# Performance work log

Hardware: AMD Instinct MI355X
Metric: run time of the kernel (lower is better)

The kernel has to match this reference:

```python
"""One layer of a hybrid autoregressive decoder trunk (Hymba-style parallel head groups).

Inputs:
  x          (BATCH, SEQ, D_MODEL) float32  residual stream
  p          (DEPTH, BATCH, SEQ, 256) float32 per-layer input embeddings
  positions  (BATCH, SEQ) int32 absolute token positions (used by rotary)
  plus all learned parameters (leading DEPTH axis).
Output: (BATCH, SEQ, D_MODEL).

Per layer (DeepNorm post-norm):
  h   = x @ W_in  -> [q | k | v | conv_a | conv_gate]
  att = sliding-window GQA (window 128, per-head sinks, partial rotary) on q,k,v
  cnv = Conformer conv group: GLU -> causal depthwise conv(31) -> LayerNorm -> swish
  x   = LN1(alpha * x + concat(att, cnv) @ W_out)
  r   = alpha * x + PEER(x)
  x   = LN2(r + sigmoid(r @ W_gate) * (p[i] @ W_ple))
"""
import jax, jax.numpy as jnp
from jax import lax

D_MODEL = 1024
BATCH = 16
SEQ = 2048
DEPTH = 1

N_Q_HEADS = 8
N_KV_HEADS = 2
HEAD_DIM = 64
ATTN_WIDTH = N_Q_HEADS * HEAD_DIM
KV_WIDTH = N_KV_HEADS * HEAD_DIM
WINDOW = 128
BLOCK = 128
ROPE_THETA = 500000.0
ROPE_DIM = HEAD_DIM // 4
CONV_WIDTH = D_MODEL - ATTN_WIDTH
CONV_WIDTH_K = 31
MIX_WIDTH = ATTN_WIDTH + CONV_WIDTH
IN_WIDTH = ATTN_WIDTH + 2 * KV_WIDTH + 2 * CONV_WIDTH
PEER_HEADS = 8
N_KEYS = 128
N_EXPERTS = N_KEYS * N_KEYS
PEER_QUERY_DIM = 256
PEER_HALF = PEER_QUERY_DIM // 2
PEER_TOPK = 16
PEER_CHUNK = 128
PLE_DIM = 256
DEEPNORM_ALPHA = (2 * DEPTH) ** 0.25
DEEPNORM_BETA = (8 * DEPTH) ** -0.25
LN_EPS = 1e-5
NEG_INF = -1e30


def layer_norm(x, g, b):
    xf = x.astype(jnp.float32)
    mu = jnp.mean(xf, axis=-1, keepdims=True)
    var = jnp.mean(jnp.square(xf - mu), axis=-1, keepdims=True)
    y = (xf - mu) * lax.rsqrt(var + LN_EPS) * g.astype(jnp.float32) + b.astype(jnp.float32)
    return y.astype(x.dtype)


def partial_rotary(t, positions):
    half = ROPE_DIM // 2
    inv_freq = ROPE_THETA ** (-jnp.arange(half, dtype=jnp.float32) * (2.0 / ROPE_DIM))
    ang = positions.astype(jnp.float32)[..., None] * inv_freq
    cos = jnp.cos(ang)[:, :, None, :]
    sin = jnp.sin(ang)[:, :, None, :]
    tr = t[..., :ROPE_DIM].astype(jnp.float32)
    t1, t2 = tr[..., :half], tr[..., half:]
    rot = jnp.concatenate([t1 * cos - t2 * sin, t2 * cos + t1 * sin], axis=-1).astype(t.dtype)
    return jnp.concatenate([rot, t[..., ROPE_DIM:]], axis=-1)


def sliding_window_attention(q, k, v, sinks):
    b, s = q.shape[0], q.shape[1]
    nb = s // BLOCK
    g = N_Q_HEADS // N_KV_HEADS
    qb = q.reshape(b, nb, BLOCK, N_KV_HEADS, g, HEAD_DIM)

    def band(t):
        tp = jnp.pad(t, ((0, 0), (BLOCK, 0), (0, 0), (0, 0)))
        tp = tp.reshape(b, nb + 1, BLOCK, N_KV_HEADS, HEAD_DIM)
        return jnp.concatenate([tp[:, :-1], tp[:, 1:]], axis=2)

    kb, vb = band(k), band(v)
    scores = jnp.einsum('bnqkgd,bnskd->bnkgqs', qb, kb).astype(jnp.float32) * (HEAD_DIM ** -0.5)
    qi = jnp.arange(BLOCK)[:, None]
    si = jnp.arange(2 * BLOCK)[None, :]
    diff = qi + BLOCK - si
    blk = jnp.arange(nb)[:, None, None]
    valid = (diff >= 0) & (diff < WINDOW) & (blk * BLOCK - BLOCK + si[None] >= 0)
    scores = jnp.where(valid[None, :, None, None], scores, NEG_INF)
    sink = sinks.astype(jnp.float32).reshape(1, 1, N_KV_HEADS, g, 1, 1)
    m = jnp.maximum(jnp.max(scores, axis=-1, keepdims=True), sink)
    e = jnp.exp(scores - m)
    denom = jnp.sum(e, axis=-1, keepdims=True) + jnp.exp(sink - m)
    probs = (e / denom).astype(v.dtype)
    out = jnp.einsum('bnkgqs,bnskd->bnqkgd', probs, vb)
    return out.reshape(b, s, ATTN_WIDTH)


def conv_group(a, gate, conv_w, conv_b, ln_g, ln_b):
    h = a * jax.nn.sigmoid(gate)
    h = lax.conv_general_dilated(
        h, conv_w[:, None, :].astype(h.dtype), window_strides=(1,),
        padding=((CONV_WIDTH_K - 1, 0),),
        dimension_numbers=('NWC', 'WIO', 'NWC'),
        feature_group_count=CONV_WIDTH) + conv_b
    h = layer_norm(h, ln_g, ln_b)
    return jax.nn.silu(h)


def peer(x, w_query, sub_keys, u_table, v_table):
    b, s, d = x.shape
    t = b * s
    xt = x.reshape(t, d)
    q = (xt @ w_query).reshape(t, PEER_HEADS, 2, PEER_HALF)
    sc = jnp.einsum('thpc,hpnc->thpn', q, sub_keys).astype(jnp.float32)
    top_s, top_i = lax.top_k(sc, PEER_TOPK)
    cand = top_s[:, :, 0, :, None] + top_s[:, :, 1, None, :]
    best_s, best_c = lax.top_k(cand.reshape(t, PEER_HEADS, PEER_TOPK * PEER_TOPK), PEER_TOPK)
    i1 = jnp.take_along_axis(top_i[:, :, 0], best_c // PEER_TOPK, axis=-1)
    i2 = jnp.take_along_axis(top_i[:, :, 1], best_c % PEER_TOPK, axis=-1)
    n_chunks = t // PEER_CHUNK
    ids = (i1 * N_KEYS + i2).reshape(n_chunks, PEER_CHUNK, PEER_HEADS * PEER_TOPK)
    gates = jax.nn.softmax(best_s, axis=-1).astype(x.dtype).reshape(n_chunks, PEER_CHUNK, PEER_HEADS * PEER_TOPK)
    xc = xt.reshape(n_chunks, PEER_CHUNK, d)

    def chunk(args):
        xk, idk, gk = args
        u = jnp.take(u_table, idk, axis=0)
        h = jnp.einsum('cd,ced->ce', xk, u)
        act = jax.nn.gelu(h, approximate=False) * gk
        return jnp.einsum('ce,ced->cd', act, jnp.take(v_table, idk, axis=0))

    out = lax.map(chunk, (xc, ids, gates))
    return out.reshape(b, s, d)


def setup_inputs(seed: int = 0) -> dict:
    key = jax.random.key(seed)
    ks = jax.random.split(key, 24)
    f32 = jnp.float32
    nrm = lambda k, shape, scale: jax.random.normal(k, shape, f32) * scale
    x = jax.random.normal(ks[0], (BATCH, SEQ, D_MODEL), f32)
    p = jax.random.normal(ks[1], (DEPTH, BATCH, SEQ, PLE_DIM), f32)
    offsets = jax.random.randint(ks[2], (BATCH,), 0, 1024, dtype=jnp.int32)
    positions = (offsets[:, None] + jnp.arange(SEQ, dtype=jnp.int32)[None, :]).astype(jnp.int32)
    return {
        "x": x,
        "p": p,
        "positions": positions,
        "w_in": nrm(ks[3], (DEPTH, D_MODEL, IN_WIDTH), D_MODEL ** -0.5),
        "sinks": nrm(ks[4], (DEPTH, N_Q_HEADS), 0.5),
        "conv_w": nrm(ks[5], (DEPTH, CONV_WIDTH_K, CONV_WIDTH), CONV_WIDTH_K ** -0.5),
        "conv_b": nrm(ks[6], (DEPTH, CONV_WIDTH), 0.01),
        "conv_ln_g": 1.0 + nrm(ks[7], (DEPTH, CONV_WIDTH), 0.02),
        "conv_ln_b": nrm(ks[8], (DEPTH, CONV_WIDTH), 0.01),
        "w_out": nrm(ks[9], (DEPTH, MIX_WIDTH, D_MODEL), DEEPNORM_BETA * MIX_WIDTH ** -0.5),
        "ln1_g": 1.0 + nrm(ks[10], (DEPTH, D_MODEL), 0.02),
        "ln1_b": nrm(ks[11], (DEPTH, D_MODEL), 0.01),
        "peer_query": nrm(ks[12], (DEPTH, D_MODEL, PEER_HEADS * PEER_QUERY_DIM), D_MODEL ** -0.5),
        "peer_keys": nrm(ks[13], (DEPTH, PEER_HEADS, 2, N_KEYS, PEER_HALF), PEER_HALF ** -0.5),
        "peer_u": nrm(ks[14], (DEPTH, N_EXPERTS, D_MODEL), D_MODEL ** -0.5),
        "peer_v": nrm(ks[15], (DEPTH, N_EXPERTS, D_MODEL), DEEPNORM_BETA * PEER_HEADS ** -0.5),
        "ple_proj": nrm(ks[16], (DEPTH, PLE_DIM, D_MODEL), DEEPNORM_BETA * PLE_DIM ** -0.5),
        "ple_gate": nrm(ks[17], (DEPTH, D_MODEL, D_MODEL), D_MODEL ** -0.5),
        "ln2_g": 1.0 + nrm(ks[18], (DEPTH, D_MODEL), 0.02),
        "ln2_b": nrm(ks[19], (DEPTH, D_MODEL), 0.01),
    }


def reference(x, p, positions, w_in, sinks, conv_w, conv_b, conv_ln_g, conv_ln_b, w_out,
              ln1_g, ln1_b, peer_query, peer_keys, peer_u, peer_v, ple_proj, ple_gate,
              ln2_g, ln2_b):
    b, s, _ = x.shape
    splits = [ATTN_WIDTH, ATTN_WIDTH + KV_WIDTH, ATTN_WIDTH + 2 * KV_WIDTH,
              ATTN_WIDTH + 2 * KV_WIDTH + CONV_WIDTH]
    for i in range(DEPTH):
        h = x @ w_in[i]
        q, k, v, ca, cg = jnp.split(h, splits, axis=-1)
        q = partial_rotary(q.reshape(b, s, N_Q_HEADS, HEAD_DIM), positions)
        k = partial_rotary(k.reshape(b, s, N_KV_HEADS, HEAD_DIM), positions)
        v = v.reshape(b, s, N_KV_HEADS, HEAD_DIM)
        attn = sliding_window_attention(q, k, v, sinks[i])
        conv = conv_group(ca, cg, conv_w[i], conv_b[i], conv_ln_g[i], conv_ln_b[i])
        mixed = jnp.concatenate([attn, conv], axis=-1) @ w_out[i]
        x = layer_norm(DEEPNORM_ALPHA * x + mixed, ln1_g[i], ln1_b[i])
        r = DEEPNORM_ALPHA * x + peer(x, peer_query[i], peer_keys[i], peer_u[i], peer_v[i])
        e = jax.nn.sigmoid(r @ ple_gate[i]) * (p[i] @ ple_proj[i])
        x = layer_norm(r + e, ln2_g[i], ln2_b[i])
    return x
```

## Files before the change

### kernel.hip

```cpp
#include <hip/hip_runtime.h>
#include <stdint.h>
#include <cstdio>

typedef unsigned short bf16_t;
typedef short bf16x8 __attribute__((ext_vector_type(8)));
typedef float f32x4 __attribute__((ext_vector_type(4)));
typedef unsigned u32x4 __attribute__((ext_vector_type(4)));
typedef float f32x2 __attribute__((ext_vector_type(2)));
typedef long i64;

#define T_TOK 32768
#define SEQ 2048
#define DM 1024
#define INW 1792
#define ALPHA 1.189207115002721f
#define LN_EPS 1e-5f

__device__ __forceinline__ bf16_t f2bf(float f) {
    unsigned u = __float_as_uint(f);
    u += 0x7fffu + ((u >> 16) & 1u);
    return (bf16_t)(u >> 16);
}
__device__ __forceinline__ float bf2f(bf16_t b) { return __uint_as_float(((unsigned)b) << 16); }
__device__ __forceinline__ float bflo(unsigned w) { return __uint_as_float(w << 16); }
// ... 677 lines not shown
    for (int i = 0; i < 16; ++i) K[i] = v[0][i];
}
#define RT_STEPS 33
template <bool PRE, bool NEXT>
__device__ __forceinline__ void route_gemm(const Params& p, unsigned char* smem, int m0, int h, f32x16 (&S)[8], int nm0, int nh, int& sp) {
    LDS_AS unsigned char* lds = (LDS_AS unsigned char*)smem;
    const int tid = threadIdx.x, lane = tid & 63, wid = __builtin_amdgcn_readfirstlane(tid >> 6);
    const int r32 = lane & 31, hh = lane >> 5;
    const int prow = lane >> 2, pc = (lane & 3) ^ ((4 - ((prow >> 2) & 3)) & 3);
    const bf16_t* gA = p.y1b + (size_t)(m0 + wid * 32 + prow) * DM + pc * 8;
    const bf16_t* gB = p.MT + (size_t)(h * 256 + wid * 64 + prow) * DM + pc * 8;
    const bf16_t* eA = p.yext + (size_t)(m0 + wid * 32 + prow) * 32 + pc * 8;
    const bf16_t* eB = p.mext + (size_t)(h * 256 + wid * 64 + prow) * 32 + pc * 8;
    const size_t r16 = (size_t)16 * DM;
#define RH_ISSUE_AT(pa, sa, pb, sb_, st) do { \
        _Pragma("unroll") for (int _i = 0; _i < 2; ++_i) \
            __builtin_amdgcn_global_load_lds((const unsigned*)((pa) + _i * (sa)), (LDS_AS unsigned*)(lds + (st) * GW_STAGE + (wid * 2 + _i) * 1024), 16, 0, 0); \
        _Pragma("unroll") for (int _i = 0; _i < 4; ++_i) \
            __builtin_amdgcn_global_load_lds((const unsigned*)((pb) + _i * (sb_)), (LDS_AS unsigned*)(lds + (st) * GW_STAGE + 8192 + (wid * 4 + _i) * 1024), 16, 0, 0); \
        } while (0)
#pragma unroll
    for (int mt = 0; mt < 8; ++mt)
#pragma unroll
        for (int r = 0; r < 16; ++r) S[mt][r] = 0.f;
    const int fx = (4 - ((r32 >> 2) & 3)) & 3;
    const int toff = (wid * 32 + r32) * 64, koff = 8192 + r32 * 64;
    if (!PRE) RH_ISSUE_AT(gA, r16, gB, r16, sp);
#pragma unroll 1
    for (int kt = 0; kt < RT_STEPS; ++kt) {
        const int st = (kt + sp) & 1;
        asm volatile("s_waitcnt vmcnt(0)" ::: "memory");
        __builtin_amdgcn_s_barrier();
        asm volatile("" ::: "memory");
        if (kt + 1 < RT_STEPS - 1) RH_ISSUE_AT(gA + (size_t)(kt + 1) * 32, r16, gB + (size_t)(kt + 1) * 32, r16, st ^ 1);
        else if (kt + 1 == RT_STEPS - 1) RH_ISSUE_AT(eA, (size_t)(16 * 32), eB, (size_t)(16 * 32), st ^ 1);
        else if (NEXT) {
            const bf16_t* qA = p.y1b + (size_t)(nm0 + wid * 32 + prow) * DM + pc * 8;
            const bf16_t* qB = p.MT + (size_t)(nh * 256 + wid * 64 + prow) * DM + pc * 8;
            RH_ISSUE_AT(qA, r16, qB, r16, st ^ 1);
        }
        const LDS_AS unsigned char* sb = lds + st * GW_STAGE;
#pragma unroll
        for (int k16 = 0; k16 < 2; ++k16) {
            const int sw = ((k16 * 2 + hh) ^ fx) * 16;
            const bf16x8 b = *(const LDS_AS bf16x8*)(sb + toff + sw);
#pragma unroll
            for (int mt = 0; mt < 8; ++mt) {
                const bf16x8 a = *(const LDS_AS bf16x8*)(sb + koff + mt * 2048 + sw);
                S[mt] = __builtin_amdgcn_mfma_f32_32x32x16_bf16(a, b, S[mt], 0, 0, 0);
            }
        }
        asm volatile("s_waitcnt lgkmcnt(0)" ::: "memory");
        __builtin_amdgcn_s_barrier();
        asm volatile("" ::: "memory");
    }
    sp ^= (RT_STEPS & 1);
#undef RH_ISSUE_AT
}

__device__ void ph_route(const Params& p, unsigned char* smem, const int vb) {
    const int tid = threadIdx.x, lane = tid & 63, wid = tid >> 6;
    const int r32 = lane & 31, hh = lane >> 5;
    const int hmask = -hh;
    int* KL = (int*)(smem + 2 * GW_STAGE + (size_t)wid * 32 * 33 * 4);
    const int nunits = (T_TOK / 128) * 8;
    bool pre = false; int sp = 0;
    for (int u = vb; u < nunits; u += gridDim.x) {
        const int m0 = (u >> 3) * 128, h = u & 7;
        const int un = u + gridDim.x;
        const bool has_next = un < nunits;
        const int nm0 = ((has_next ? un : u) >> 3) * 128, nh = (has_next ? un : u) & 7;
        float mu, rstd;
        {
            const float* stp = p.stats + (size_t)(m0 + wid * 32 + r32) * 16;
            const f32x4 a = *(const f32x4*)(stp), b = *(const f32x4*)(stp + 4), c4 = *(const f32x4*)(stp + 8), d = *(const f32x4*)(stp + 12);
            const float sm = (a[0] + a[2]) + (b[0] + b[2]) + (c4[0] + c4[2]) + (d[0] + d[2]);
            const float sq = (a[1] + a[3]) + (b[1] + b[3]) + (c4[1] + c4[3]) + (d[1] + d[3]);
            mu = sm * (1.0f / 1024.0f);
            rstd = rsqrtf(fmaxf(sq * (1.0f / 1024.0f) - mu * mu, 0.f) + LN_EPS);
        }
        {
            bf16_t* ye = p.yext + (size_t)(m0 + wid * 32 + r32) * 32 + hh * 16;
            const u32x4 z4 = {0u, 0u, 0u, 0u};
            u32x4 c0 = z4; if (hh == 0) c0[0] = pack2(-mu, __builtin_amdgcn_rcpf(rstd));
            *(u32x4*)(ye) = c0; *(u32x4*)(ye + 8) = z4;
        }
        f32x16 S[8];
        if (pre) { if (has_next) route_gemm<true, true>(p, smem, m0, h, S, nm0, nh, sp); else route_gemm<true, false>(p, smem, m0, h, S, nm0, nh, sp); }
        else     { if (has_next) route_gemm<false, true>(p, smem, m0, h, S, nm0, nh, sp); else route_gemm<false, false>(p, smem, m0, h, S, nm0, nh, sp); }
        int K0[16], K1[16];
        route_topk(S, 0, hh, K0);
        route_topk(S, 1, hh, K1);
        pre = has_next;
#pragma unroll
        for (int i = 0; i < 16; ++i) KL[r32 * 33 + hh * 16 + i] = K0[i] ^ ((K0[i] ^ K1[i]) & hmask);
        float s1[16], s2[16];
#pragma unroll
        for (int i = 0; i < 16; ++i) { s1[i] = key2f(K0[i] & ~0x7F); s2[i] = key2f(K1[i] & ~0x7F); }
        int c[4][16];
#pragma unroll
        for (int i = 0; i < 16; ++i)
#pragma unroll
            for (int j = 0; j < 16; ++j)
                if ((i + 1) * (j + 1) <= 16) {
                    constexpr int OFFS[16] = {0, 16, 24, 29, 33, 36, 38, 40, 42, 43, 44, 45, 46, 47, 48, 49};
                    const int q = OFFS[i] + j;
                    c[q >> 4][q & 15] = (f2key(s1[i] + s2[j]) & ~0xFF) | (255 - (i * 16 + j));
                }
#pragma unroll
        for (int qq = 50; qq < 64; ++qq) c[qq >> 4][qq & 15] = (int)0x80000000;
        top16_of_64(c);
        const float mx = key2f(c[0][0] & ~0xFF);
        float e[16]; float den = 0.f;
#pragma unroll
        for (int i = 0; i < 16; ++i) { e[i] = __expf(rstd * (key2f(c[0][i] & ~0xFF) - mx)); den += e[i]; }
        const float inv = __builtin_amdgcn_rcpf(den);
        const size_t ob = (size_t)(m0 + wid * 32 + r32) * 128 + h * 16 + hh * 8;
        int idv[8]; float gv[8];
#pragma unroll
        for (int qq = 0; qq < 8; ++qq) {
            const int F = c[0][qq] ^ ((c[0][qq] ^ c[0][8 + qq]) & hmask);
            gv[qq] = __int_as_float(__float_as_int(e[qq]) ^ ((__float_as_int(e[qq]) ^ __float_as_int(e[8 + qq])) & hmask)) * inv;
            const int idx = 255 - (F & 0xFF);
            const int k0 = KL[r32 * 33 + (idx >> 4)], k1 = KL[r32 * 33 + 16 + (idx & 15)];
            idv[qq] = (127 - (k0 & 0x7F)) * 128 + (127 - (k1 & 0x7F));
        }
        *(int4*)(p.ids + ob) = make_int4(idv[0], idv[1], idv[2], idv[3]);
        *(int4*)(p.ids + ob + 4) = make_int4(idv[4], idv[5], idv[6], idv[7]);
        *(float4*)(p.gates + ob) = make_float4(gv[0], gv[1], gv[2], gv[3]);
        *(float4*)(p.gates + ob + 4) = make_float4(gv[4], gv[5], gv[6], gv[7]);
    }
}

__device__ __forceinline__ f32x2 row_dot(const u32x4 w, const f32x2 (&x)[8], f32x2 acc) {
#pragma unroll
    for (int k = 0; k < 4; ++k) {
        acc = __builtin_amdgcn_cvt_pk_f32_fp8(w[k], false) * x[2 * k] + acc;
        acc = __builtin_amdgcn_cvt_pk_f32_fp8(w[k], true) * x[2 * k + 1] + acc;
    }
    return acc;
}
__device__ __forceinline__ float gelu_gate(float h, float g) { return 0.5f * h * (1.0f + erff(h * 0.70710678118654752f)) * g; }

__device__ __forceinline__ void ld_ids16(const int* __restrict__ q, int (&idv)[16]) {
    const int4* idp = (const int4*)q;
#pragma unroll
    for (int k = 0; k < 4; ++k) { const int4 v = idp[k]; idv[4 * k] = v.x; idv[4 * k + 1] = v.y; idv[4 * k + 2] = v.z; idv[4 * k + 3] = v.w; }
}
__device__ __forceinline__ void ld_f16(const float* __restrict__ q, float (&a)[16]) {
    const f32x4* ap = (const f32x4*)q;
#pragma unroll
    for (int k = 0; k < 4; ++k) { const f32x4 v = ap[k]; a[4 * k] = v[0]; a[4 * k + 1] = v[1]; a[4 * k + 2] = v[2]; a[4 * k + 3] = v[3]; }
}
#define PU_TOK(n) (t0 + ((n) < ntok ? (n) : ntok - 1) * stride)
#define PU_RAW_ST(n, ri, rx) do { LDS_AS unsigned char* _b = ring + ((n) & 1) * 1024; *(LDS_AS u32x2*)(_b + lane * 8) = ri; *(LDS_AS u32x2*)(_b + 512 + lane * 8) = rx; } while (0)
#define PU_IDS(n, idv) do { const LDS_AS u32x4* _q = (const LDS_AS u32x4*)(ring + ((n) & 1) * 1024 + g * 64); \
        _Pragma("unroll") for (int _k = 0; _k < 4; ++_k) { const u32x4 _v = _q[_k]; idv[4 * _k] = (int)_v[0]; idv[4 * _k + 1] = (int)_v[1]; idv[4 * _k + 2] = (int)_v[2]; idv[4 * _k + 3] = (int)_v[3]; } } while (0)
__device__ void ph_peer_u(const Params& p, unsigned char* smem, const int vb) {
    const int lane = threadIdx.x & 63, wid = __builtin_amdgcn_readfirstlane(threadIdx.x >> 6);
    const int q = lane >> 3, c = lane & 7, j = lane & 15, kb = lane >> 4;
    const int nlb = gridDim.x >> 3, s = vb / nlb, lb = vb - s * nlb;
    const int stride = nlb * 4, t0 = lb * 4 + wid;
    const int ntok = (T_TOK - t0 + stride - 1) / stride;
    if (ntok <= 0) return;
    LDS_AS unsigned char* wb = (LDS_AS unsigned char*)smem + wid * 18432;
    LDS_AS unsigned char* ring = wb + 16384;
    const unsigned char* ubase = p.u8 + (size_t)s * (16384 * 128) + ((c ^ q) * 16);
    const unsigned char* rsrc; unsigned rstr;
    if (lane < 32) { rsrc = (const unsigned char*)p.ids + lane * 16; rstr = 512; }
    else if (lane < 48) { rsrc = (const unsigned char*)p.y1b + s * 256 + (lane - 32) * 16; rstr = 2048; }
    else { rsrc = (const unsigned char*)p.stats + ((2 * s + 1) >> 2) * 16; rstr = 64; }
#define PM_TOK(n) (t0 + ((n) < ntok ? (n) : ntok - 1) * stride)
#define PM_RING(n) do { if (lane < 49) __builtin_amdgcn_global_load_lds((const unsigned*)(rsrc + (size_t)PM_TOK(n) * rstr), (LDS_AS unsigned*)(ring + ((n) & 1) * 1024), 16, 0, 0); } while (0)
#define PM_IDS(n, ia, ib) do { const LDS_AS u32x4* _q = (const LDS_AS u32x4*)(ring + ((n) & 1) * 1024 + q * 32); \
        const u32x4 _a0 = _q[0], _a1 = _q[1], _b0 = _q[16], _b1 = _q[17]; \
        ia[0] = _a0[0]; ia[1] = _a0[1]; ia[2] = _a0[2]; ia[3] = _a0[3]; ia[4] = _a1[0]; ia[5] = _a1[1]; ia[6] = _a1[2]; ia[7] = _a1[3]; \
        ib[0] = _b0[0]; ib[1] = _b0[1]; ib[2] = _b0[2]; ib[3] = _b0[3]; ib[4] = _b1[0]; ib[5] = _b1[1]; ib[6] = _b1[2]; ib[7] = _b1[3]; } while (0)
#define PM_DMA(i, id) __builtin_amdgcn_global_load_lds((const unsigned*)(ubase + (size_t)(id) * 128), (LDS_AS unsigned*)(wb + (i) * 1024), 16, 0, 0)
    if (lane < 8) *(LDS_AS unsigned*)(ring + 960 + lane * 4) = 0u;
    const LDS_AS unsigned char* brd = wb + j * 128 + (((2 * kb) ^ (j & 7)) * 16);
    const int bx1 = 16 - 32 * ((j ^ 0) & 1 ? 1 : 0);
    const LDS_AS unsigned char* ard = ring + (j == 0 ? 832 + kb * 32 : j == 1 ? 1024 + 832 + kb * 32 : 960);
    PM_RING(0); PM_RING(1);
    asm volatile("s_waitcnt vmcnt(0)" ::: "memory");
    {
        unsigned ia[8], ib[8]; PM_IDS(0, ia, ib);
#pragma unroll
        for (int m = 0; m < 4; ++m) { PM_DMA(2 * m, ia[m]); PM_DMA(2 * m + 1, ib[m]); }
#pragma unroll
        for (int m = 4; m < 8; ++m) { PM_DMA(2 * m, ia[m]); PM_DMA(2 * m + 1, ib[m]); }
    }
    const int sqi = ((2 * s + 1) & 3) * 4;
#pragma unroll 1
    for (int n = 0; n < ntok; ++n) {
        const int t = t0 + n * stride;
        LDS_AS unsigned char* slot = ring + (n & 1) * 1024;
        const unsigned xw = *(const LDS_AS unsigned*)(slot + 512 + lane * 4);
        const float ssq = *(const LDS_AS float*)(slot + 768 + sqi);
        const int e2 = (int)(__float_as_uint(ssq) >> 23) - 126;
        int eh = (e2 + 1) >> 1; eh = eh < -60 ? -60 : (eh > 60 ? 60 : eh);
        const float sc = __uint_as_float((unsigned)(127 + 8 - eh) << 23), isc = __uint_as_float((unsigned)(127 - 8 + eh) << 23);
        const float x0 = bflo(xw) * sc, x1 = bfhi(xw) * sc;
        const unsigned h8 = (unsigned)__builtin_amdgcn_cvt_pk_fp8_f32(x0, x1, 0, false);
        const f32x2 hd = __builtin_amdgcn_cvt_pk_f32_fp8((int)h8, false);
        const unsigned l8 = (unsigned)__builtin_amdgcn_cvt_pk_fp8_f32(x0 - hd.x, x1 - hd.y, 0, false);
        *(LDS_AS unsigned short*)(ring + 832 + lane * 2) = (unsigned short)h8;
        *(LDS_AS unsigned short*)(ring + 1024 + 832 + lane * 2) = (unsigned short)l8;
        const u32x4 xa0 = *(const LDS_AS u32x4*)(ard), xa1 = *(const LDS_AS u32x4*)(ard + 16);
        i64 xa[4];
        xa[0] = (i64)(((unsigned long long)xa0[1] << 32) | xa0[0]); xa[1] = (i64)(((unsigned long long)xa0[3] << 32) | xa0[2]);
        xa[2] = (i64)(((unsigned long long)xa1[1] << 32) | xa1[0]); xa[3] = (i64)(((unsigned long long)xa1[3] << 32) | xa1[2]);
        f32x4 acc[8];
        asm volatile("s_waitcnt vmcnt(8)" ::: "memory");
#pragma unroll
        for (int m = 0; m < 4; ++m) {
            const u32x4 b0 = *(const LDS_AS u32x4*)(brd + m * 2048), b1 = *(const LDS_AS u32x4*)(brd + m * 2048 + bx1);
            f32x4 a = {0.f, 0.f, 0.f, 0.f};
            a = __builtin_amdgcn_mfma_f32_16x16x32_fp8_fp8(xa[0], (i64)(((unsigned long long)b0[1] << 32) | b0[0]), a, 0, 0, 0);
            a = __builtin_amdgcn_mfma_f32_16x16x32_fp8_fp8(xa[1], (i64)(((unsigned long long)b0[3] << 32) | b0[2]), a, 0, 0, 0);
            a = __builtin_amdgcn_mfma_f32_16x16x32_fp8_fp8(xa[2], (i64)(((unsigned long long)b1[1] << 32) | b1[0]), a, 0, 0, 0);
            a = __builtin_amdgcn_mfma_f32_16x16x32_fp8_fp8(xa[3], (i64)(((unsigned long long)b1[3] << 32) | b1[2]), a, 0, 0, 0);
            acc[m] = a;
        }
        {
            unsigned ia[8], ib[8]; PM_IDS(n + 1, ia, ib);
            PM_RING(n + 2);
#pragma unroll
            for (int m = 0; m < 4; ++m) { PM_DMA(2 * m, ia[m]); PM_DMA(2 * m + 1, ib[m]); }
            asm volatile("s_waitcnt vmcnt(9)" ::: "memory");
#pragma unroll
            for (int m = 4; m < 8; ++m) {
                const u32x4 b0 = *(const LDS_AS u32x4*)(brd + m * 2048), b1 = *(const LDS_AS u32x4*)(brd + m * 2048 + bx1);
                f32x4 a = {0.f, 0.f, 0.f, 0.f};
                a = __builtin_amdgcn_mfma_f32_16x16x32_fp8_fp8(xa[0], (i64)(((unsigned long long)b0[1] << 32) | b0[0]), a, 0, 0, 0);
                a = __builtin_amdgcn_mfma_f32_16x16x32_fp8_fp8(xa[1], (i64)(((unsigned long long)b0[3] << 32) | b0[2]), a, 0, 0, 0);
                a = __builtin_amdgcn_mfma_f32_16x16x32_fp8_fp8(xa[2], (i64)(((unsigned long long)b1[1] << 32) | b1[0]), a, 0, 0, 0);
                a = __builtin_amdgcn_mfma_f32_16x16x32_fp8_fp8(xa[3], (i64)(((unsigned long long)b1[3] << 32) | b1[2]), a, 0, 0, 0);
                acc[m] = a;
            }
#pragma unroll
            for (int m = 4; m < 8; ++m) { PM_DMA(2 * m, ia[m]); PM_DMA(2 * m + 1, ib[m]); }
        }
        if (lane < 16) {
            u32x4 o;
#pragma unroll
            for (int k = 0; k < 4; ++k) o[k] = pack2((acc[2 * k][0] + acc[2 * k][1]) * isc, (acc[2 * k + 1][0] + acc[2 * k + 1][1]) * isc);
            *(u32x4*)(p.hp + ((size_t)t * 8 + s) * 128 + lane * 8) = o;
        }
    }
    asm volatile("s_waitcnt vmcnt(0)" ::: "memory");
}
__device__ void ph_peer_act(const Params& p, unsigned char* smem, const int vb) {
    const int lane = threadIdx.x & 63, wid = threadIdx.x >> 6;
    unsigned* lsc = (unsigned*)smem;
    __syncthreads();
    for (int i = threadIdx.x; i < 16384 / 4; i += 256) *(u32x4*)(lsc + 4 * i) = *(const u32x4*)((const unsigned*)p.sc2 + 4 * i);
    __syncthreads();
    for (int t = vb * 4 + wid; t < T_TOK; t += gridDim.x * 4) {
        f32x2 h = {0.f, 0.f};
#pragma unroll
        for (int s = 0; s < 8; ++s) { const unsigned w = *(const unsigned*)(p.hp + ((size_t)t * 8 + s) * 128 + 2 * lane); h += (f32x2){bflo(w), bfhi(w)}; }
        f32x2 pq = *(const f32x2*)(p.stats + (size_t)t * 16 + (lane & 7) * 2);
        pq.x += __shfl_xor(pq.x, 1); pq.y += __shfl_xor(pq.y, 1); pq.x += __shfl_xor(pq.x, 2); pq.y += __shfl_xor(pq.y, 2); pq.x += __shfl_xor(pq.x, 4); pq.y += __shfl_xor(pq.y, 4);
        const float mu = pq.x * (1.0f / 1024.0f), rstd = rsqrtf(fmaxf(pq.y * (1.0f / 1024.0f) - mu * mu, 0.f) + LN_EPS);
        int2 id = *(const int2*)(p.ids + (size_t)t * 128 + 2 * lane);
        id.x &= 0x3fff; id.y &= 0x3fff;
        const f32x2 gt = *(const f32x2*)(p.gates + (size_t)t * 128 + 2 * lane);
        const unsigned s0 = lsc[id.x], s1 = lsc[id.y];
        const unsigned c0 = p.cb2[id.x], c1 = p.cb2[id.y];
        f32x2 a;
        a.x = gelu_gate(rstd * (h.x * bflo(s0) - mu * bflo(c0)) + bfhi(c0), gt.x) * bfhi(s0);
        a.y = gelu_gate(rstd * (h.y * bflo(s1) - mu * bflo(c1)) + bfhi(c1), gt.y) * bfhi(s1);
        *(f32x2*)(p.gates + (size_t)t * 128 + 2 * lane) = a;
        if (lane < 2) {
            const unsigned pb = __float_as_uint(lane ? rstd : mu);
            *(int2*)(p.ids + (size_t)t * 128 + 2 * lane) = make_int2(id.x | (int)(pb & 0xffff0000u), id.y | (int)(pb << 16));
        }
    }
}
__device__ void ph_peer_v(const Params& p, unsigned char* smem, const int vb) {
    const int lane = threadIdx.x & 63, wid = __builtin_amdgcn_readfirstlane(threadIdx.x >> 6), g = lane >> 3, c = lane & 7;
    const int nlb = gridDim.x >> 3, s = vb / nlb, lb = vb - s * nlb;
    const bool b4 = (lane & 16) != 0, b3 = (lane & 8) != 0;
    const unsigned char* vbase = p.v8 + (size_t)s * (16384 * 128) + c * 16;
    const int stride = nlb * 4, t0 = lb * 4 + wid;
    const int ntok = (T_TOK - t0 + stride - 1) / stride;
    if (ntok <= 0) return;
    const int d0 = s * 128 + c * 16 + 2 * g;
    LDS_AS unsigned char* ring = (LDS_AS unsigned char*)smem + wid * 2048;
    const int* idg = p.ids + 2 * lane;
    const float* ag = p.gates + 2 * lane;
#define PV_RAW_LD(n, ri, rx) do { const int _t = PU_TOK(n); ri = *(const u32x2*)(idg + (size_t)_t * 128); rx = *(const u32x2*)(ag + (size_t)_t * 128); } while (0)
    u32x4 wA[8], wB[8]; u32x2 ri, rx;
    float mu_c, rs_c;
    const f32x2 g2 = *(const f32x2*)(p.ln1_g + d0), b2 = *(const f32x2*)(p.ln1_b + d0);
    {
        u32x2 i0, x0, i1, x1v;
        PV_RAW_LD(0, i0, x0); PV_RAW_LD(1, i1, x1v); PV_RAW_LD(2, ri, rx);
        PU_RAW_ST(0, i0, x0); PU_RAW_ST(1, i1, x1v);
        int id0[16]; PU_IDS(0, id0);
        mu_c = __uint_as_float(((unsigned)__builtin_amdgcn_readlane(id0[0], 0) & 0xffff0000u) | ((unsigned)__builtin_amdgcn_readlane(id0[1], 0) >> 16));
        rs_c = __uint_as_float(((unsigned)__builtin_amdgcn_readlane(id0[2], 0) & 0xffff0000u) | ((unsigned)__builtin_amdgcn_readlane(id0[3], 0) >> 16));
#pragma unroll
        for (int i = 0; i < 16; ++i) id0[i] &= 0x3fff;
#pragma unroll
        for (int i = 0; i < 8; ++i) wA[i] = *(const u32x4*)(vbase + (size_t)id0[i] * 128);
#pragma unroll
        for (int i = 0; i < 8; ++i) wB[i] = *(const u32x4*)(vbase + (size_t)id0[8 + i] * 128);
    }
#pragma unroll 1
    for (int n = 0; n < ntok; ++n) {
        const int t = t0 + n * stride;
        const unsigned yw = *(const unsigned*)(p.y1b + (size_t)t * DM + d0);
        const float mu = mu_c, rs = rs_c;
        const f32x2 xv = {(bflo(yw) - mu) * rs * g2.x + b2.x, (bfhi(yw) - mu) * rs * g2.y + b2.y};
        float ac[16];
        {
            const LDS_AS f32x4* q = (const LDS_AS f32x4*)(ring + (n & 1) * 1024 + 512 + g * 64);
#pragma unroll
            for (int k = 0; k < 4; ++k) { const f32x4 v4 = q[k]; ac[4 * k] = v4[0]; ac[4 * k + 1] = v4[1]; ac[4 * k + 2] = v4[2]; ac[4 * k + 3] = v4[3]; }
        }
        int idn[16]; PU_IDS(n + 1, idn);
        mu_c = __uint_as_float(((unsigned)__builtin_amdgcn_readlane(idn[0], 0) & 0xffff0000u) | ((unsigned)__builtin_amdgcn_readlane(idn[1], 0) >> 16));
        rs_c = __uint_as_float(((unsigned)__builtin_amdgcn_readlane(idn[2], 0) & 0xffff0000u) | ((unsigned)__builtin_amdgcn_readlane(idn[3], 0) >> 16));
#pragma unroll
        for (int i = 0; i < 16; ++i) idn[i] &= 0x3fff;
        f32x2 acc[8];
#pragma unroll
        for (int k = 0; k < 8; ++k) acc[k] = (f32x2){0.f, 0.f};
#pragma unroll
        for (int i = 0; i < 8; ++i) {
            const f32x2 a2 = {ac[i], ac[i]};
#pragma unroll
            for (int k = 0; k < 4; ++k) {
                acc[2 * k] = __builtin_amdgcn_cvt_pk_f32_fp8(wA[i][k], false) * a2 + acc[2 * k];
                acc[2 * k + 1] = __builtin_amdgcn_cvt_pk_f32_fp8(wA[i][k], true) * a2 + acc[2 * k + 1];
            }
        }
#pragma unroll
        for (int i = 0; i < 8; ++i) wA[i] = *(const u32x4*)(vbase + (size_t)idn[i] * 128);
#pragma unroll
        for (int i = 0; i < 8; ++i) {
            const f32x2 a2 = {ac[8 + i], ac[8 + i]};
#pragma unroll
            for (int k = 0; k < 4; ++k) {
                acc[2 * k] = __builtin_amdgcn_cvt_pk_f32_fp8(wB[i][k], false) * a2 + acc[2 * k];
                acc[2 * k + 1] = __builtin_amdgcn_cvt_pk_f32_fp8(wB[i][k], true) * a2 + acc[2 * k + 1];
            }
        }
#pragma unroll
        for (int i = 0; i < 8; ++i) wB[i] = *(const u32x4*)(vbase + (size_t)idn[8 + i] * 128);
        PU_RAW_ST(n + 2, ri, rx);
        PV_RAW_LD(n + 3, ri, rx);
        float v[16];
#pragma unroll
        for (int k = 0; k < 8; ++k) { v[2 * k] = acc[k].x; v[2 * k + 1] = acc[k].y; }
#pragma unroll
        for (int j2 = 0; j2 < 8; ++j2) {
            auto r = __builtin_amdgcn_permlane32_swap(__float_as_uint(v[j2]), __float_as_uint(v[j2 + 8]), false, false);
            v[j2] = __uint_as_float(r[0]) + __uint_as_float(r[1]);
        }
#pragma unroll
        for (int j2 = 0; j2 < 4; ++j2) { const float keep = b4 ? v[j2 + 4] : v[j2], send = b4 ? v[j2] : v[j2 + 4]; v[j2] = keep + __shfl_xor(send, 16); }
#pragma unroll
        for (int j2 = 0; j2 < 2; ++j2) { const float keep = b3 ? v[j2 + 2] : v[j2], send = b3 ? v[j2] : v[j2 + 2]; v[j2] = keep + __shfl_xor(send, 8); }
        const float r0 = ALPHA * xv.x + v[0], r1 = ALPHA * xv.y + v[1];
        *(unsigned*)(p.rb + (size_t)t * DM + d0) = pack2(r0, r1);
    }
}

__device__ void ph_gemm_ple(const Params& p, unsigned char* smem, const int vb) {
    const int ntn = DM / 128;
    const int tid = threadIdx.x, lane = tid & 63, wid = tid >> 6, wr = wid >> 1, wc = wid & 1, fr = lane & 15, fq = lane >> 4;
    const int ntiles = (T_TOK / 128) * ntn;
    bool pre = false;
    for (int t = vb; t < ntiles; t += gridDim.x) {
        const int m0 = (t / ntn) * 128, n0 = (t % ntn) * 128;
        const int tn = t + gridDim.x;
        const bool has_next = tn < ntiles;
        const bf16_t* nA = p.pb + (size_t)((has_next ? tn : t) / ntn) * 128 * 256;
        const bf16_t* nB = p.WpT + (size_t)((has_next ? tn : t) % ntn) * 128 * 256;
        const bf16_t* gA = p.rb + (size_t)m0 * DM; const bf16_t* gB = p.WgT + (size_t)n0 * DM;
        f32x4 acc[4][4], acc2[4][4]; zero_acc(acc); zero_acc(acc2);
        if (pre) gemm128<true, true>(p.pb + (size_t)m0 * 256, 256, p.WpT + (size_t)n0 * 256, 256, 256, smem, acc2, gA, DM, gB, DM);
        else     gemm128<false, true>(p.pb + (size_t)m0 * 256, 256, p.WpT + (size_t)n0 * 256, 256, 256, smem, acc2, gA, DM, gB, DM);
        if (has_next) gemm128<true, true>(gA, DM, gB, DM, DM, smem, acc, nA, 256, nB, 256);
        else          gemm128<true, false>(gA, DM, gB, DM, DM, smem, acc);
        pre = has_next;
#pragma unroll
        for (int mi = 0; mi < 4; ++mi) {
            const int row = m0 + wr * 64 + mi * 16 + fr;
#pragma unroll
            for (int ni = 0; ni < 4; ++ni) {
                const int col = n0 + wc * 64 + ni * 16 + fq * 4;
                const u32x2 rw = *(const u32x2*)(p.rb + (size_t)row * DM + col);
                f32x4 rv = {bflo(rw[0]), bfhi(rw[0]), bflo(rw[1]), bfhi(rw[1])};
#pragma unroll
                for (int r = 0; r < 4; ++r) rv[r] += sigmul(acc2[mi][ni][r], acc[mi][ni][r]);
                *(f32x4*)(p.out + (size_t)row * DM + col) = rv;
            }
        }
    }
}

#define XB_TMO      128
#define XB_XCNT(j)  (256  + 64 * (j))
#define XB_XSUB(j)  (1280 + 64 * (j))
#define XB_XGEN(j)  (2304 + 64 * (j))
#define XB_TOP      3328
#define XB_TOPGEN   3392
#define XCD_BAR_WORDS 3456
#define XB_SPIN_CAP (1u << 20)
__device__ __forceinline__ unsigned xb_ld(unsigned* p)              { return __hip_atomic_load(p, __ATOMIC_RELAXED, __HIP_MEMORY_SCOPE_AGENT); }
__device__ __forceinline__ unsigned xb_add(unsigned* p, unsigned v) { return __hip_atomic_fetch_add(p, v, __ATOMIC_RELAXED, __HIP_MEMORY_SCOPE_AGENT); }
__device__ __forceinline__ unsigned xb_xcc_id() { return (unsigned)__builtin_amdgcn_s_getreg((3 << 11) | 20) & 0xFu; }
#define XB_SPIN(cond, bar) do { unsigned _sp = 0; while (cond) { __builtin_amdgcn_s_sleep(1); \
    if ((++_sp & 255u) == 0u) { if (xb_ld(&(bar)[XB_TMO])) break; if (_sp > XB_SPIN_CAP) { atomicAdd(&(bar)[XB_TMO], 1u); break; } } } } while (0)
struct XcdBarrier { unsigned* bar; unsigned x; volatile LDS_AS unsigned* st; };
__device__ __forceinline__ XcdBarrier xcd_barrier_post(unsigned* bar, volatile LDS_AS unsigned* st) {
    XcdBarrier b; b.bar = bar; b.x = xb_xcc_id(); b.st = st;
    if (threadIdx.x == 0) st[3] = xb_add(&bar[XB_XCNT(b.x)], 1u);
    return b;
}
__device__ __forceinline__ void xcd_barrier_complete(unsigned* bar, unsigned x, unsigned rank, unsigned& nloc, unsigned& nx, unsigned& vb) {
    const unsigned G = gridDim.x;
    unsigned sum, cnt, mine, sp = 0u; bool even;
    for (;;) {
        sum = 0u; cnt = 0u; mine = 0u; even = true;
#pragma unroll
        for (unsigned j = 0; j < 16; ++j) {
            const unsigned c = xb_ld(&bar[XB_XCNT(j)]); sum += c; cnt += (c > 0u) ? 1u : 0u; mine = (j == x) ? c : mine;
            even = even && (c == ((j < 8u) ? (G >> 3) : 0u));
        }
        if (sum == G) break;
        __builtin_amdgcn_s_sleep(1);
        if ((++sp & 255u) == 0u) { if (xb_ld(&bar[XB_TMO])) break; if (sp > XB_SPIN_CAP) { atomicAdd(&bar[XB_TMO], 1u); break; } }
    }
    nloc = mine > 0u ? mine : 1u; nx = cnt > 0u ? cnt : 1u;
    vb = (even && sum == G && (G & 7u) == 0u) ? (x * (G >> 3) + rank) : blockIdx.x;
}
__device__ __forceinline__ void xcd_barrier(const XcdBarrier& b) {
    asm volatile("s_waitcnt vmcnt(0)" ::: "memory");
    __syncthreads();
    if (threadIdx.x == 0) {
        unsigned* bar = b.bar;
        __builtin_amdgcn_s_waitcnt(0);
        unsigned nloc = b.st[0], nx = b.st[1];
        if (nloc == 0u) { unsigned vb; xcd_barrier_complete(bar, b.x, b.st[3], nloc, nx, vb); b.st[0] = nloc; b.st[1] = nx; b.st[2] = vb; }
        const unsigned old = xb_add(&bar[XB_XSUB(b.x)], 1u);
        const unsigned gen = old / nloc;
        if (old + 1u == (gen + 1u) * nloc) {
            __builtin_amdgcn_fence(__ATOMIC_RELEASE, "agent");
            asm volatile("s_waitcnt vmcnt(0)" ::: "memory");
            const unsigned og = xb_add(&bar[XB_TOP], 1u);
            const unsigned tg = og / nx;
            if (og + 1u == (tg + 1u) * nx) xb_add(&bar[XB_TOPGEN], 1u);
            else XB_SPIN(xb_ld(&bar[XB_TOPGEN]) == tg, bar);
            __builtin_amdgcn_fence(__ATOMIC_ACQUIRE, "agent");
            xb_add(&bar[XB_XGEN(b.x)], 1u);
            asm volatile("s_waitcnt vmcnt(0)" ::: "memory");
        } else {
            XB_SPIN(xb_ld(&bar[XB_XGEN(b.x)]) == gen, bar);
            __builtin_amdgcn_fence(__ATOMIC_ACQUIRE, "agent");
            asm volatile("s_waitcnt vmcnt(0)" ::: "memory");
        }
    }
    __syncthreads();
}

#define SMEM_PHASE (256 * ASTR * 2 * 2)
#define SMEM_BYTES (SMEM_PHASE + 16)
__global__ void __launch_bounds__(256, 2) mega(Params p) {
    __shared__ __attribute__((aligned(16))) unsigned char smem[SMEM_BYTES];
    volatile LDS_AS unsigned* st = (volatile LDS_AS unsigned*)(LDS_AS unsigned char*)(smem + SMEM_PHASE);
    if (threadIdx.x < 4) st[threadIdx.x] = 0u;
    __syncthreads();
    const XcdBarrier gb = xcd_barrier_post(p.bar, st);
    ph_prep(p, smem);            xcd_barrier(gb);
    const int vb = (int)st[2];
    ph_gemm_in(p, smem, vb);     xcd_barrier(gb);
    ph_attn(p, smem, vb);
    ph_conv(p, smem, vb);        xcd_barrier(gb);
    ph_mprep(p, smem, vb);
    ph_gemm_out(p, smem, vb);    xcd_barrier(gb);
    ph_route(p, smem, vb);       xcd_barrier(gb);
    ph_peer_u(p, smem, vb);      xcd_barrier(gb);
    ph_peer_act(p, smem, vb);    xcd_barrier(gb);
    ph_peer_v(p, smem, vb);      xcd_barrier(gb);
    ph_gemm_ple(p, smem, vb);    xcd_barrier(gb);
    ph_ln2(p, vb);
}

extern "C" void kernel_launch(void* const* d_in, const int* in_sizes, int n_in, void* d_out, int out_size, void* d_ws, size_t ws_size,
                              hipStream_t stream) {
    Params p{};
    p.x = (const float*)d_in[0]; p.p = (const float*)d_in[1]; p.pos = (const int*)d_in[2];
    p.w_in = (const float*)d_in[3]; p.sinks = (const float*)d_in[4]; p.conv_w = (const float*)d_in[5]; p.conv_b = (const float*)d_in[6];
    p.cln_g = (const float*)d_in[7]; p.cln_b = (const float*)d_in[8]; p.w_out = (const float*)d_in[9]; p.ln1_g = (const float*)d_in[10];
    p.ln1_b = (const float*)d_in[11]; p.wq = (const float*)d_in[12]; p.keys = (const float*)d_in[13]; p.pu = (const float*)d_in[14];
    p.pv = (const float*)d_in[15]; p.ple_proj = (const float*)d_in[16]; p.ple_gate = (const float*)d_in[17]; p.ln2_g = (const float*)d_in[18];
    p.ln2_b = (const float*)d_in[19];
    p.out = (float*)d_out;
    unsigned char* ws = (unsigned char*)d_ws;
    const size_t MiB = 1024 * 1024;
    p.y1 = (float*)(ws + 0 * MiB);
    p.hb = (bf16_t*)(ws + 128 * MiB);
    p.hp = (bf16_t*)(ws + 128 * MiB);
    p.xb = (bf16_t*)(ws + 256 * MiB);
    p.mixb = (bf16_t*)(ws + 320 * MiB);
    p.rb = (bf16_t*)(ws + 320 * MiB);
    p.pb = (bf16_t*)(ws + 384 * MiB);
    p.u8 = (unsigned char*)(ws + 400 * MiB);
    p.v8 = (unsigned char*)(ws + 416 * MiB);
    p.sc2 = (bf16_t*)(ws + 432 * MiB);
    p.rope = (float*)(ws + 434 * MiB);
    p.stats = (float*)(ws + 436 * MiB);
    p.cb2 = (unsigned*)(ws + 438 * MiB);
    p.mext = (bf16_t*)(ws + 440 * MiB);
    p.yext = (bf16_t*)(ws + 442 * MiB);
    p.y1b = (bf16_t*)(ws + 0 * MiB);
    p.ids = (int*)(ws + 464 * MiB);
// ... 27 lines not shown
```

Before: 1.402 ms.

## Move PEER value expansion to fp8 MFMA with LDS-staged DMA of expert rows

Rewrites the PEER value-projection phase so that gathered expert value rows are DMA'd into LDS with global_load_lds and multiplied with fp8 MFMA via transposed LDS reads, replacing per-lane scalar fp8 unpack-and-FMA with shuffle reductions. The activation phase now quantizes each token's gated activations into hi/lo fp8 pairs with a shared power-of-two scale, packed in MFMA operand order, and stores the scale exponent alongside mu/rstd in the ids words. The peer_u DMA swizzle is also changed to alternate the XOR key for odd slots. The intent is to turn the VALU-bound gather-matvec into a matrix-core workload with overlapped DMA. The cost is extra quantization error from the two-term fp8 split and more complex swizzle and waitcnt logic.

```diff
diff --git a/kernel.hip b/kernel.hip
--- a/kernel.hip
+++ b/kernel.hip
@@ -853,10 +853,6 @@
 #pragma unroll
     for (int k = 0; k < 4; ++k) { const f32x4 v = ap[k]; a[4 * k] = v[0]; a[4 * k + 1] = v[1]; a[4 * k + 2] = v[2]; a[4 * k + 3] = v[3]; }
 }
-#define PU_TOK(n) (t0 + ((n) < ntok ? (n) : ntok - 1) * stride)
-#define PU_RAW_ST(n, ri, rx) do { LDS_AS unsigned char* _b = ring + ((n) & 1) * 1024; *(LDS_AS u32x2*)(_b + lane * 8) = ri; *(LDS_AS u32x2*)(_b + 512 + lane * 8) = rx; } while (0)
-#define PU_IDS(n, idv) do { const LDS_AS u32x4* _q = (const LDS_AS u32x4*)(ring + ((n) & 1) * 1024 + g * 64); \
-        _Pragma("unroll") for (int _k = 0; _k < 4; ++_k) { const u32x4 _v = _q[_k]; idv[4 * _k] = (int)_v[0]; idv[4 * _k + 1] = (int)_v[1]; idv[4 * _k + 2] = (int)_v[2]; idv[4 * _k + 3] = (int)_v[3]; } } while (0)
 __device__ void ph_peer_u(const Params& p, unsigned char* smem, const int vb) {
     const int lane = threadIdx.x & 63, wid = __builtin_amdgcn_readfirstlane(threadIdx.x >> 6);
     const int q = lane >> 3, c = lane & 7, j = lane & 15, kb = lane >> 4;
@@ -867,6 +863,7 @@
     LDS_AS unsigned char* wb = (LDS_AS unsigned char*)smem + wid * 18432;
     LDS_AS unsigned char* ring = wb + 16384;
     const unsigned char* ubase = p.u8 + (size_t)s * (16384 * 128) + ((c ^ q) * 16);
+    const unsigned char* ubase1 = p.u8 + (size_t)s * (16384 * 128) + ((c ^ q ^ 1) * 16);
     const unsigned char* rsrc; unsigned rstr;
     if (lane < 32) { rsrc = (const unsigned char*)p.ids + lane * 16; rstr = 512; }
     else if (lane < 48) { rsrc = (const unsigned char*)p.y1b + s * 256 + (lane - 32) * 16; rstr = 2048; }
@@ -877,11 +874,11 @@
         const u32x4 _a0 = _q[0], _a1 = _q[1], _b0 = _q[16], _b1 = _q[17]; \
         ia[0] = _a0[0]; ia[1] = _a0[1]; ia[2] = _a0[2]; ia[3] = _a0[3]; ia[4] = _a1[0]; ia[5] = _a1[1]; ia[6] = _a1[2]; ia[7] = _a1[3]; \
         ib[0] = _b0[0]; ib[1] = _b0[1]; ib[2] = _b0[2]; ib[3] = _b0[3]; ib[4] = _b1[0]; ib[5] = _b1[1]; ib[6] = _b1[2]; ib[7] = _b1[3]; } while (0)
-#define PM_DMA(i, id) __builtin_amdgcn_global_load_lds((const unsigned*)(ubase + (size_t)(id) * 128), (LDS_AS unsigned*)(wb + (i) * 1024), 16, 0, 0)
-    if (lane < 8) *(LDS_AS unsigned*)(ring + 960 + lane * 4) = 0u;
-    const LDS_AS unsigned char* brd = wb + j * 128 + (((2 * kb) ^ (j & 7)) * 16);
-    const int bx1 = 16 - 32 * ((j ^ 0) & 1 ? 1 : 0);
-    const LDS_AS unsigned char* ard = ring + (j == 0 ? 832 + kb * 32 : j == 1 ? 1024 + 832 + kb * 32 : 960);
+#define PM_DMA(i, id) __builtin_amdgcn_global_load_lds((const unsigned*)((((i) & 1) ? ubase1 : ubase) + (size_t)(id) * 128), (LDS_AS unsigned*)(wb + (i) * 1024), 16, 0, 0)
+    const int key = (j & 7) ^ (j >> 3);
+    const LDS_AS unsigned char* brd = wb + j * 128 + (((2 * kb) ^ key) * 16);
+    const int bx1 = (key & 1) ? -16 : 16;
+    const LDS_AS unsigned char* ard = ring + (j & 1) * 1024 + 832 + kb * 32;
     PM_RING(0); PM_RING(1);
     asm volatile("s_waitcnt vmcnt(0)" ::: "memory");
     {
@@ -954,9 +951,12 @@
 __device__ void ph_peer_act(const Params& p, unsigned char* smem, const int vb) {
     const int lane = threadIdx.x & 63, wid = threadIdx.x >> 6;
     unsigned* lsc = (unsigned*)smem;
+    LDS_AS unsigned char* img = (LDS_AS unsigned char*)smem + 65536 + wid * 256;
     __syncthreads();
     for (int i = threadIdx.x; i < 16384 / 4; i += 256) *(u32x4*)(lsc + 4 * i) = *(const u32x4*)((const unsigned*)p.sc2 + 4 * i);
     __syncthreads();
+    const int e0 = 2 * lane, e1 = e0 + 1;
+    const int ix0 = (e0 & 3) * 32 + ((e0 >> 2) & 3) * 8 + (e0 >> 4), ix1 = (e1 & 3) * 32 + ((e1 >> 2) & 3) * 8 + (e1 >> 4);
     for (int t = vb * 4 + wid; t < T_TOK; t += gridDim.x * 4) {
         f32x2 h = {0.f, 0.f};
 #pragma unroll
@@ -972,102 +972,112 @@
         f32x2 a;
         a.x = gelu_gate(rstd * (h.x * bflo(s0) - mu * bflo(c0)) + bfhi(c0), gt.x) * bfhi(s0);
         a.y = gelu_gate(rstd * (h.y * bflo(s1) - mu * bflo(c1)) + bfhi(c1), gt.y) * bfhi(s1);
-        *(f32x2*)(p.gates + (size_t)t * 128 + 2 * lane) = a;
-        if (lane < 2) {
-            const unsigned pb = __float_as_uint(lane ? rstd : mu);
+        float am = fmaxf(fabsf(a.x), fabsf(a.y));
+#pragma unroll
+        for (int o = 32; o >= 1; o >>= 1) am = fmaxf(am, __shfl_xor(am, o));
+        int be = (int)(__float_as_uint(am) >> 23); be = be < 20 ? 20 : (be > 240 ? 240 : be);
+        const float sc = __uint_as_float((unsigned)(261 - be) << 23);
+        const unsigned iscb = (unsigned)(be - 7) << 23;
+        const float x0 = a.x * sc, x1 = a.y * sc;
+        const unsigned h8 = (unsigned)__builtin_amdgcn_cvt_pk_fp8_f32(x0, x1, 0, false);
+        const f32x2 hd = __builtin_amdgcn_cvt_pk_f32_fp8((int)h8, false);
+        const unsigned l8 = (unsigned)__builtin_amdgcn_cvt_pk_fp8_f32(x0 - hd.x, x1 - hd.y, 0, false);
+        img[ix0] = (unsigned char)h8; img[ix1] = (unsigned char)(h8 >> 8);
+        img[128 + ix0] = (unsigned char)l8; img[128 + ix1] = (unsigned char)(l8 >> 8);
+        const unsigned iw = *(const LDS_AS unsigned*)(img + lane * 4);
+        *(unsigned*)((unsigned char*)p.gates + (size_t)t * 512 + lane * 4) = iw;
+        if (lane < 3) {
+            const unsigned pb = lane == 0 ? __float_as_uint(mu) : (lane == 1 ? __float_as_uint(rstd) : iscb);
             *(int2*)(p.ids + (size_t)t * 128 + 2 * lane) = make_int2(id.x | (int)(pb & 0xffff0000u), id.y | (int)(pb << 16));
         }
     }
 }
+typedef int v2i32 __attribute__((ext_vector_type(2)));
 __device__ void ph_peer_v(const Params& p, unsigned char* smem, const int vb) {
-    const int lane = threadIdx.x & 63, wid = __builtin_amdgcn_readfirstlane(threadIdx.x >> 6), g = lane >> 3, c = lane & 7;
+    const int lane = threadIdx.x & 63, wid = __builtin_amdgcn_readfirstlane(threadIdx.x >> 6);
+    const int q = lane >> 3, c = lane & 7, j = lane & 15, kb = lane >> 4;
     const int nlb = gridDim.x >> 3, s = vb / nlb, lb = vb - s * nlb;
-    const bool b4 = (lane & 16) != 0, b3 = (lane & 8) != 0;
-    const unsigned char* vbase = p.v8 + (size_t)s * (16384 * 128) + c * 16;
     const int stride = nlb * 4, t0 = lb * 4 + wid;
     const int ntok = (T_TOK - t0 + stride - 1) / stride;
     if (ntok <= 0) return;
-    const int d0 = s * 128 + c * 16 + 2 * g;
-    LDS_AS unsigned char* ring = (LDS_AS unsigned char*)smem + wid * 2048;
-    const int* idg = p.ids + 2 * lane;
-    const float* ag = p.gates + 2 * lane;
-#define PV_RAW_LD(n, ri, rx) do { const int _t = PU_TOK(n); ri = *(const u32x2*)(idg + (size_t)_t * 128); rx = *(const u32x2*)(ag + (size_t)_t * 128); } while (0)
-    u32x4 wA[8], wB[8]; u32x2 ri, rx;
-    float mu_c, rs_c;
+    LDS_AS unsigned char* wb = (LDS_AS unsigned char*)smem + wid * 18432;
+    LDS_AS unsigned char* ring = wb + 16384;
+    const unsigned char* vbase = p.v8 + (size_t)s * (16384 * 128) + ((c ^ q) * 16);
+    const unsigned char* vbase1 = p.v8 + (size_t)s * (16384 * 128) + ((c ^ q ^ 1) * 16);
+    const unsigned char* rsrc; unsigned rstr;
+    if (lane < 32) { rsrc = (const unsigned char*)p.ids + lane * 16; rstr = 512; }
+    else if (lane < 48) { rsrc = (const unsigned char*)p.gates + (lane - 32) * 16; rstr = 512; }
+    else { rsrc = (const unsigned char*)p.y1b + s * 256 + (lane - 48) * 16; rstr = 2048; }
+#define PV_RING(n) __builtin_amdgcn_global_load_lds((const unsigned*)(rsrc + (size_t)PM_TOK(n) * rstr), (LDS_AS unsigned*)(ring + ((n) & 1) * 1024), 16, 0, 0)
+#define PV_IDS(n, idv) do { const LDS_AS u32x4* _q = (const LDS_AS u32x4*)(ring + ((n) & 1) * 1024 + q * 64); \
+        _Pragma("unroll") for (int _k = 0; _k < 4; ++_k) { const u32x4 _v = _q[_k]; idv[4 * _k] = _v[0] & 0x3fffu; idv[4 * _k + 1] = _v[1] & 0x3fffu; idv[4 * _k + 2] = _v[2] & 0x3fffu; idv[4 * _k + 3] = _v[3] & 0x3fffu; } } while (0)
+#define PV_DMA(i, id) __builtin_amdgcn_global_load_lds((const unsigned*)((((i) & 1) ? vbase1 : vbase) + (size_t)(id) * 128), (LDS_AS unsigned*)(wb + (i) * 1024), 16, 0, 0)
+    const int key = (j >> 1) ^ (kb & 1);
+    const LDS_AS unsigned char* tb = wb + (8 * kb + (j >> 1)) * 128 + (j & 1) * 8;
+    const LDS_AS unsigned char* ard = ring + 512 + (j & 1) * 128 + kb * 32;
+    const int dl = 32 * kb + (j & 1) * 16 + (j & 14), d0 = s * 128 + dl;
     const f32x2 g2 = *(const f32x2*)(p.ln1_g + d0), b2 = *(const f32x2*)(p.ln1_b + d0);
+    PV_RING(0); PV_RING(1);
+    asm volatile("s_waitcnt vmcnt(0)" ::: "memory");
     {
-        u32x2 i0, x0, i1, x1v;
-        PV_RAW_LD(0, i0, x0); PV_RAW_LD(1, i1, x1v); PV_RAW_LD(2, ri, rx);
-        PU_RAW_ST(0, i0, x0); PU_RAW_ST(1, i1, x1v);
-        int id0[16]; PU_IDS(0, id0);
-        mu_c = __uint_as_float(((unsigned)__builtin_amdgcn_readlane(id0[0], 0) & 0xffff0000u) | ((unsigned)__builtin_amdgcn_readlane(id0[1], 0) >> 16));
-        rs_c = __uint_as_float(((unsigned)__builtin_amdgcn_readlane(id0[2], 0) & 0xffff0000u) | ((unsigned)__builtin_amdgcn_readlane(id0[3], 0) >> 16));
-#pragma unroll
-        for (int i = 0; i < 16; ++i) id0[i] &= 0x3fff;
-#pragma unroll
-        for (int i = 0; i < 8; ++i) wA[i] = *(const u32x4*)(vbase + (size_t)id0[i] * 128);
-#pragma unroll
-        for (int i = 0; i < 8; ++i) wB[i] = *(const u32x4*)(vbase + (size_t)id0[8 + i] * 128);
+        unsigned idv[16]; PV_IDS(0, idv);
+#pragma unroll
+        for (int i = 0; i < 16; ++i) PV_DMA(i, idv[i]);
     }
 #pragma unroll 1
     for (int n = 0; n < ntok; ++n) {
         const int t = t0 + n * stride;
-        const unsigned yw = *(const unsigned*)(p.y1b + (size_t)t * DM + d0);
-        const float mu = mu_c, rs = rs_c;
-        const f32x2 xv = {(bflo(yw) - mu) * rs * g2.x + b2.x, (bfhi(yw) - mu) * rs * g2.y + b2.y};
-        float ac[16];
+        const LDS_AS unsigned char* slot = ring + (n & 1) * 1024;
+        const u32x4 xa0 = *(const LDS_AS u32x4*)(ard + (n & 1) * 1024), xa1 = *(const LDS_AS u32x4*)(ard + (n & 1) * 1024 + 16);
+        const u32x4 hd4 = *(const LDS_AS u32x4*)(slot);
+        const unsigned hd5 = *(const LDS_AS unsigned*)(slot + 16);
+        const unsigned yw = *(const LDS_AS unsigned*)(slot + 768 + dl * 2);
+        i64 xa[4];
+        xa[0] = (i64)(((unsigned long long)xa0[1] << 32) | xa0[0]); xa[1] = (i64)(((unsigned long long)xa0[3] << 32) | xa0[2]);
+        xa[2] = (i64)(((unsigned long long)xa1[1] << 32) | xa1[0]); xa[3] = (i64)(((unsigned long long)xa1[3] << 32) | xa1[2]);
+        const float mu = __uint_as_float((hd4[0] & 0xffff0000u) | (hd4[1] >> 16)), rs = __uint_as_float((hd4[2] & 0xffff0000u) | (hd4[3] >> 16));
+        const float isc = __uint_as_float(hd5 & 0xffff0000u);
+        f32x4 acc[8];
+#pragma unroll
+        for (int ct = 0; ct < 8; ++ct) acc[ct] = (f32x4){0.f, 0.f, 0.f, 0.f};
+        asm volatile("s_waitcnt vmcnt(8)" ::: "memory");
+#pragma unroll
+        for (int ks = 0; ks < 2; ++ks)
+#pragma unroll
+            for (int ct = 0; ct < 8; ++ct) {
+                const v2i32 bv = __builtin_amdgcn_ds_read_tr8_b64_v2i32((LDS_AS v2i32*)(tb + ks * 4096 + ((ct ^ key) << 4)));
+                acc[ct] = __builtin_amdgcn_mfma_f32_16x16x32_fp8_fp8(xa[ks], (i64)(((unsigned long long)(unsigned)bv[1] << 32) | (unsigned)bv[0]), acc[ct], 0, 0, 0);
+            }
         {
-            const LDS_AS f32x4* q = (const LDS_AS f32x4*)(ring + (n & 1) * 1024 + 512 + g * 64);
-#pragma unroll
-            for (int k = 0; k < 4; ++k) { const f32x4 v4 = q[k]; ac[4 * k] = v4[0]; ac[4 * k + 1] = v4[1]; ac[4 * k + 2] = v4[2]; ac[4 * k + 3] = v4[3]; }
-        }
-        int idn[16]; PU_IDS(n + 1, idn);
-        mu_c = __uint_as_float(((unsigned)__builtin_amdgcn_readlane(idn[0], 0) & 0xffff0000u) | ((unsigned)__builtin_amdgcn_readlane(idn[1], 0) >> 16));
-        rs_c = __uint_as_float(((unsigned)__builtin_amdgcn_readlane(idn[2], 0) & 0xffff0000u) | ((unsigned)__builtin_amdgcn_readlane(idn[3], 0) >> 16));
-#pragma unroll
-        for (int i = 0; i < 16; ++i) idn[i] &= 0x3fff;
-        f32x2 acc[8];
-#pragma unroll
-        for (int k = 0; k < 8; ++k) acc[k] = (f32x2){0.f, 0.f};
-#pragma unroll
-        for (int i = 0; i < 8; ++i) {
-            const f32x2 a2 = {ac[i], ac[i]};
-#pragma unroll
-            for (int k = 0; k < 4; ++k) {
-                acc[2 * k] = __builtin_amdgcn_cvt_pk_f32_fp8(wA[i][k], false) * a2 + acc[2 * k];
-                acc[2 * k + 1] = __builtin_amdgcn_cvt_pk_f32_fp8(wA[i][k], true) * a2 + acc[2 * k + 1];
-            }
-        }
-#pragma unroll
-        for (int i = 0; i < 8; ++i) wA[i] = *(const u32x4*)(vbase + (size_t)idn[i] * 128);
-#pragma unroll
-        for (int i = 0; i < 8; ++i) {
-            const f32x2 a2 = {ac[8 + i], ac[8 + i]};
-#pragma unroll
-            for (int k = 0; k < 4; ++k) {
-                acc[2 * k] = __builtin_amdgcn_cvt_pk_f32_fp8(wB[i][k], false) * a2 + acc[2 * k];
-                acc[2 * k + 1] = __builtin_amdgcn_cvt_pk_f32_fp8(wB[i][k], true) * a2 + acc[2 * k + 1];
-            }
-        }
-#pragma unroll
-        for (int i = 0; i < 8; ++i) wB[i] = *(const u32x4*)(vbase + (size_t)idn[8 + i] * 128);
-        PU_RAW_ST(n + 2, ri, rx);
-        PV_RAW_LD(n + 3, ri, rx);
-        float v[16];
-#pragma unroll
-        for (int k = 0; k < 8; ++k) { v[2 * k] = acc[k].x; v[2 * k + 1] = acc[k].y; }
-#pragma unroll
-        for (int j2 = 0; j2 < 8; ++j2) {
-            auto r = __builtin_amdgcn_permlane32_swap(__float_as_uint(v[j2]), __float_as_uint(v[j2 + 8]), false, false);
-            v[j2] = __uint_as_float(r[0]) + __uint_as_float(r[1]);
-        }
-#pragma unroll
-        for (int j2 = 0; j2 < 4; ++j2) { const float keep = b4 ? v[j2 + 4] : v[j2], send = b4 ? v[j2] : v[j2 + 4]; v[j2] = keep + __shfl_xor(send, 16); }
-#pragma unroll
-        for (int j2 = 0; j2 < 2; ++j2) { const float keep = b3 ? v[j2 + 2] : v[j2], send = b3 ? v[j2] : v[j2 + 2]; v[j2] = keep + __shfl_xor(send, 8); }
-        const float r0 = ALPHA * xv.x + v[0], r1 = ALPHA * xv.y + v[1];
+            unsigned idv[16]; PV_IDS(n + 1, idv);
+            PV_RING(n + 2);
+#pragma unroll
+            for (int i = 0; i < 8; ++i) PV_DMA(i, idv[i]);
+            asm volatile("s_waitcnt vmcnt(9)" ::: "memory");
+#pragma unroll
+            for (int ks = 2; ks < 4; ++ks)
+#pragma unroll
+                for (int ct = 0; ct < 8; ++ct) {
+                    const v2i32 bv = __builtin_amdgcn_ds_read_tr8_b64_v2i32((LDS_AS v2i32*)(tb + ks * 4096 + ((ct ^ key) << 4)));
+                    acc[ct] = __builtin_amdgcn_mfma_f32_16x16x32_fp8_fp8(xa[ks], (i64)(((unsigned long long)(unsigned)bv[1] << 32) | (unsigned)bv[0]), acc[ct], 0, 0, 0);
+                }
+#pragma unroll
+            for (int i = 8; i < 16; ++i) PV_DMA(i, idv[i]);
+        }
+        float va, vc;
+        {
+            const float w0 = acc[0][0] + acc[0][1], w1 = acc[1][0] + acc[1][1], w2 = acc[2][0] + acc[2][1], w3 = acc[3][0] + acc[3][1];
+            const float w4 = acc[4][0] + acc[4][1], w5 = acc[5][0] + acc[5][1], w6 = acc[6][0] + acc[6][1], w7 = acc[7][0] + acc[7][1];
+            va = kb == 0 ? w0 : (kb == 1 ? w2 : (kb == 2 ? w4 : w6));
+            vc = kb == 0 ? w1 : (kb == 1 ? w3 : (kb == 2 ? w5 : w7));
+        }
+        const bool od = (j & 1) != 0;
+        const float got = __shfl_xor(od ? va : vc, 1);
+        const float p0 = (od ? got : va) * isc, p1 = (od ? vc : got) * isc;
+        const float r0 = ALPHA * ((bflo(yw) - mu) * rs * g2.x + b2.x) + p0, r1 = ALPHA * ((bfhi(yw) - mu) * rs * g2.y + b2.y) + p1;
         *(unsigned*)(p.rb + (size_t)t * DM + d0) = pack2(r0, r1);
     }
+    asm volatile("s_waitcnt vmcnt(0)" ::: "memory");
 }
 
 __device__ void ph_gemm_ple(const Params& p, unsigned char* smem, const int vb) {
```

Measured after the change: 1.359 ms. -3.1%, faster.
